# Optimization experiments

Hardware: AMD Instinct MI355X
Metric: run time of the kernel (lower is better)

Reference implementation:

```python
import jax, jax.numpy as jnp
from jax import lax
import numpy as np

D_MODEL = 1024
BATCH = 4
SEQ = 8192
DEPTH = 2

HEAD_DIM = 64
FOX_HEADS = 8
RET_HEADS = 8
FOX_WIDTH = FOX_HEADS * HEAD_DIM
RET_WIDTH = RET_HEADS * HEAD_DIM
EVEN_MIX_WIDTH = FOX_WIDTH + RET_WIDTH
FOX_Q_BLOCK = 128
RET_CHUNK = 128
EVEN_SIZES = (FOX_WIDTH, FOX_WIDTH, FOX_WIDTH, FOX_HEADS, RET_WIDTH, RET_WIDTH, RET_WIDTH, EVEN_MIX_WIDTH)
EVEN_IN = sum(EVEN_SIZES)
EVEN_SPLITS = tuple(int(v) for v in np.cumsum(EVEN_SIZES)[:-1])
NSA_HEADS = 16
NSA_KV_GROUPS = 4
NSA_HEADS_PER_GROUP = NSA_HEADS // NSA_KV_GROUPS
NSA_WIDTH = NSA_HEADS * HEAD_DIM
NSA_KV_WIDTH = NSA_KV_GROUPS * HEAD_DIM
N_BRANCH = 3
CMP_BLOCK = 32
CMP_STRIDE = 16
CMP_HIDDEN = 256
SLC_BLOCK = 64
SLC_TOPK = 16
WINDOW = 512
NSA_Q_BLOCK = 64
ODD_SIZES = (NSA_WIDTH,) + (NSA_KV_WIDTH,) * 6 + (NSA_HEADS * N_BRANCH, NSA_WIDTH)
ODD_IN = sum(ODD_SIZES)
ODD_SPLITS = tuple(int(v) for v in np.cumsum(ODD_SIZES)[:-1])

RMS_EPS = 1e-6
GN_EPS = 1e-5
NEG = -1e30
FORCE_BONUS = 1e6


def rms_norm(x, g):
    xf = x.astype(jnp.float32)
    y = xf * lax.rsqrt(jnp.mean(xf * xf, axis=-1, keepdims=True) + RMS_EPS)
    return (y * g.astype(jnp.float32)).astype(x.dtype)


def masked_softmax(s, mask):
    s = jnp.where(mask, s, NEG)
    p = jax.nn.softmax(s, axis=-1)
    return jnp.where(mask, p, 0.0)


def alibi_slopes(n):
    return jnp.asarray(2.0 ** (-8.0 * (np.arange(n) + 1) / n), jnp.float32)


def fox_attention(q, k, v, f_logit):
    B, S, H, d = q.shape
    nb = S // FOX_Q_BLOCK
    scale = d ** -0.5
    c = jnp.cumsum(jax.nn.log_sigmoid(f_logit.astype(jnp.float32)), axis=1)
    c_h = c.transpose(0, 2, 1)
    kh = k.transpose(0, 2, 1, 3)
    vh = v.transpose(0, 2, 1, 3)
    qb = q.reshape(B, nb, FOX_Q_BLOCK, H, d).transpose(1, 0, 3, 2, 4)
    cb = c.reshape(B, nb, FOX_Q_BLOCK, H).transpose(1, 0, 3, 2)
    key_pos = jnp.arange(S)

    def block(args):
        qi, ci, bi = args
        t = bi * FOX_Q_BLOCK + jnp.arange(FOX_Q_BLOCK)
        s = jnp.einsum('bhqd,bhkd->bhqk', qi, kh).astype(jnp.float32) * scale
        s = s + ci[..., None] - c_h[:, :, None, :]
        p = masked_softmax(s, key_pos[None, :] <= t[:, None])
        return jnp.einsum('bhqk,bhkd->bhqd', p.astype(vh.dtype), vh)

    o = lax.map(block, (qb, cb, jnp.arange(nb)))
    return o.transpose(1, 0, 3, 2, 4).reshape(B, S, H, d)


def retention_decays(n_heads, chunk):
    lg = np.log(1.0 - 2.0 ** (-5.0 - np.arange(n_heads)))
    i = np.arange(chunk)
    diff = i[:, None] - i[None, :]
    inner = np.where(diff[None] >= 0, np.exp(lg[:, None, None] * np.maximum(diff, 0)[None]), 0.0)
    cross = np.exp(lg[:, None] * (i[None, :] + 1))
    kdec = np.exp(lg[:, None] * (chunk - 1 - i)[None, :])
    cdec = np.exp(lg * chunk)
    return (jnp.asarray(inner, jnp.float32), jnp.asarray(cross, jnp.float32),
            jnp.asarray(kdec, jnp.float32), jnp.asarray(cdec, jnp.float32))


def retention(q, k, v):
    B, S, H, d = q.shape
    n = S // RET_CHUNK
    inner, cross, kdec, cdec = retention_decays(H, RET_CHUNK)

    def chunks(a):
        return a.astype(jnp.float32).reshape(B, n, RET_CHUNK, H, d).transpose(1, 0, 3, 2, 4)

    qc, kc, vc = chunks(q), chunks(k) * (d ** -0.5), chunks(v)

    def step(state, xs):
        qi, ki, vi = xs
        a = jnp.einsum('bhid,bhjd->bhij', qi, ki) * inner
        o = jnp.einsum('bhij,bhje->bhie', a, vi) + jnp.einsum('bhid,bhde->bhie', qi, state) * cross[None, :, :, None]
        state = state * cdec[None, :, None, None] + jnp.einsum('bhjd,bhje->bhde', ki * kdec[None, :, :, None], vi)
        return state, o

    _, o = lax.scan(step, jnp.zeros((B, H, d, d), jnp.float32), (qc, kc, vc))
    o = o.transpose(1, 0, 3, 2, 4).reshape(B, S, H, d)
    mu = jnp.mean(o, axis=-1, keepdims=True)
    var = jnp.mean(jnp.square(o - mu), axis=-1, keepdims=True)
    return ((o - mu) * lax.rsqrt(var + GN_EPS)).reshape(B, S, H * d)


def even_layer(x, norm_g, w_in, b_f, gn_g, w_out):
    B, S, _ = x.shape
    h = rms_norm(x, norm_g)
    u = h @ w_in
    q_f, k_f, v_f, f_l, q_r, k_r, v_r, z = jnp.split(u, EVEN_SPLITS, axis=-1)
    hd = lambda a, n: a.reshape(B, S, n, HEAD_DIM)
    o_f = fox_attention(hd(q_f, FOX_HEADS), hd(k_f, FOX_HEADS), hd(v_f, FOX_HEADS), f_l + b_f)
    o_f = o_f.reshape(B, S, FOX_WIDTH)
    o_r = (retention(hd(q_r, RET_HEADS), hd(k_r, RET_HEADS), hd(v_r, RET_HEADS)) * gn_g).astype(x.dtype)
    y = jnp.concatenate([o_f, o_r], axis=-1) * jax.nn.silu(z)
    return x + y @ w_out


def compress_blocks(a, idx, pe, w1, w2):
    B = a.shape[0]
    nc, l = idx.shape
    ab = a[:, idx] + pe[None, None, :, None, :]
    ab = ab.transpose(0, 1, 3, 2, 4).reshape(B, nc, NSA_KV_GROUPS, l * HEAD_DIM)
    return jax.nn.silu(ab @ w1) @ w2


def nsa_attention(q, kc, vc, ks, vs, kw, vw, gate_logit, pe_k, pe_v, wk1, wk2, wv1, wv2):
    B, S, H, d = q.shape
    G, Hg, QB = NSA_KV_GROUPS, NSA_HEADS_PER_GROUP, NSA_Q_BLOCK
    scale = d ** -0.5
    dtype = q.dtype
    nc = (S - CMP_BLOCK) // CMP_STRIDE + 1
    idx = np.arange(nc)[:, None] * CMP_STRIDE + np.arange(CMP_BLOCK)[None, :]
    cmp_end = jnp.asarray(idx[:, -1], jnp.int32)
    k_cmp = compress_blocks(kc, idx, pe_k, wk1, wk2)
    v_cmp = compress_blocks(vc, idx, pe_v, wv1, wv2)
    ns = S // SLC_BLOCK
    topk = min(SLC_TOPK, ns)
    c0 = np.arange(nc)[:, None] * CMP_STRIDE
    s0 = np.arange(ns)[None, :] * SLC_BLOCK
    overlap = np.clip(np.minimum(c0 + CMP_BLOCK, s0 + SLC_BLOCK) - np.maximum(c0, s0), 0, None)
    cmp_to_slc = jnp.asarray(overlap / CMP_STRIDE, jnp.float32)
    slopes = alibi_slopes(H).reshape(G, Hg)[None, :, :, None, None]
    ks_g = ks.transpose(0, 2, 1, 3)
    vs_g = vs.transpose(0, 2, 1, 3)
    kw_pad = jnp.pad(kw, ((0, 0), (WINDOW, 0), (0, 0), (0, 0)))
    vw_pad = jnp.pad(vw, ((0, 0), (WINDOW, 0), (0, 0), (0, 0)))
    nqb = S // QB
    qb = q.reshape(B, nqb, QB, G, Hg, d).transpose(1, 0, 2, 3, 4, 5)
    gb = gate_logit.reshape(B, nqb, QB, G, Hg, N_BRANCH).transpose(1, 0, 2, 3, 4, 5)
    b_idx = jnp.arange(B)[:, None, None, None]
    g_idx = jnp.arange(G)[None, :, None, None]
    blk = jnp.arange(ns)

    def block(args):
        qi, gi, bi = args
        t = bi * QB + jnp.arange(QB)
        s = jnp.einsum('bqghd,bcgd->bghqc', qi, k_cmp).astype(jnp.float32) * scale
        s = s - slopes * (t[:, None] - cmp_end[None, :]).astype(jnp.float32)
        p_cmp = masked_softmax(s, cmp_end[None, :] <= t[:, None])
        o_cmp = jnp.einsum('bghqc,bcgd->bqghd', p_cmp.astype(dtype), v_cmp)
        imp = p_cmp.sum(axis=2) @ cmp_to_slc
        cur = t // SLC_BLOCK
        valid = blk[None, :] * SLC_BLOCK <= t[:, None]
        forced = (blk[None, :] == 0) | (blk[None, :] == cur[:, None]) | (blk[None, :] == cur[:, None] - 1)
        score = jnp.where(valid, imp + jnp.where(forced, FORCE_BONUS, 0.0), NEG)
        _, sel = lax.top_k(score, topk)
        tok = (sel[..., None] * SLC_BLOCK + jnp.arange(SLC_BLOCK)).reshape(B, G, QB, topk * SLC_BLOCK)
        k_sel = ks_g[b_idx, g_idx, tok]
        v_sel = vs_g[b_idx, g_idx, tok]
        s = jnp.einsum('bqghd,bgqld->bghql', qi, k_sel).astype(jnp.float32) * scale
        s = s - slopes * (t[None, None, :, None] - tok).astype(jnp.float32)[:, :, None]
        p = masked_softmax(s, (tok <= t[None, None, :, None])[:, :, None])
        o_slc = jnp.einsum('bghql,bgqld->bqghd', p.astype(dtype), v_sel)
        start = bi * QB
        k_win = lax.dynamic_slice_in_dim(kw_pad, start, QB + WINDOW, axis=1)
        v_win = lax.dynamic_slice_in_dim(vw_pad, start, QB + WINDOW, axis=1)
        sp = start - WINDOW + jnp.arange(QB + WINDOW)
        wmask = (sp[None, :] <= t[:, None]) & (sp[None, :] > t[:, None] - WINDOW) & (sp[None, :] >= 0)
        s = jnp.einsum('bqghd,bkgd->bghqk', qi, k_win).astype(jnp.float32) * scale
        s = s - slopes * (t[:, None] - sp[None, :]).astype(jnp.float32)
        p = masked_softmax(s, wmask)
        o_win = jnp.einsum('bghqk,bkgd->bqghd', p.astype(dtype), v_win)
        g = jax.nn.sigmoid(gi.astype(jnp.float32)).astype(dtype)
        return g[..., 0:1] * o_cmp + g[..., 1:2] * o_slc + g[..., 2:3] * o_win

    o = lax.map(block, (qb, gb, jnp.arange(nqb)))
    return o.transpose(1, 0, 2, 3, 4, 5).reshape(B, S, H * d)


def odd_layer(x, norm_g, w_in, b_gate, pe_k, pe_v, wk1, wk2, wv1, wv2, w_out):
    B, S, _ = x.shape
    h = rms_norm(x, norm_g)
    u = h @ w_in
    q, kc, vc, ks, vs, kw, vw, gl, z = jnp.split(u, ODD_SPLITS, axis=-1)
    kv = lambda a: a.reshape(B, S, NSA_KV_GROUPS, HEAD_DIM)
    gl = (gl + b_gate).reshape(B, S, NSA_HEADS, N_BRANCH)
    o = nsa_attention(q.reshape(B, S, NSA_HEADS, HEAD_DIM), kv(kc), kv(vc), kv(ks), kv(vs), kv(kw), kv(vw),
                      gl, pe_k, pe_v, wk1, wk2, wv1, wv2)
    return x + (o * jax.nn.silu(z)) @ w_out


def setup_inputs(seed: int = 0) -> dict:
    key = jax.random.key(seed)
    ks = jax.random.split(key, 24)
    ne = (DEPTH + 1) // 2
    no = DEPTH // 2
    nrm = lambda k, shape, sc: jax.random.normal(k, shape, jnp.float32) * sc
    fan_cmp = CMP_BLOCK * HEAD_DIM
    return {
        "x": nrm(ks[0], (BATCH, SEQ, D_MODEL), 1.0),
        "even_norm_g": 1.0 + nrm(ks[1], (ne, D_MODEL), 0.05),
        "even_w_in": nrm(ks[2], (ne, D_MODEL, EVEN_IN), D_MODEL ** -0.5),
        "even_b_f": 1.0 + nrm(ks[3], (ne, FOX_HEADS), 0.1),
        "even_gn_g": 1.0 + nrm(ks[4], (ne, RET_WIDTH), 0.05),
        "even_w_out": nrm(ks[5], (ne, EVEN_MIX_WIDTH, D_MODEL), EVEN_MIX_WIDTH ** -0.5),
        "odd_norm_g": 1.0 + nrm(ks[6], (no, D_MODEL), 0.05),
        "odd_w_in": nrm(ks[7], (no, D_MODEL, ODD_IN), D_MODEL ** -0.5),
        "odd_b_gate": nrm(ks[8], (no, NSA_HEADS * N_BRANCH), 0.1),
        "odd_pe_k": nrm(ks[9], (no, CMP_BLOCK, HEAD_DIM), 0.1),
        "odd_pe_v": nrm(ks[10], (no, CMP_BLOCK, HEAD_DIM), 0.1),
        "odd_wk1": nrm(ks[11], (no, fan_cmp, CMP_HIDDEN), fan_cmp ** -0.5),
        "odd_wk2": nrm(ks[12], (no, CMP_HIDDEN, HEAD_DIM), CMP_HIDDEN ** -0.5),
        "odd_wv1": nrm(ks[13], (no, fan_cmp, CMP_HIDDEN), fan_cmp ** -0.5),
        "odd_wv2": nrm(ks[14], (no, CMP_HIDDEN, HEAD_DIM), CMP_HIDDEN ** -0.5),
        "odd_w_out": nrm(ks[15], (no, NSA_WIDTH, D_MODEL), NSA_WIDTH ** -0.5),
        "final_g": 1.0 + nrm(ks[16], (D_MODEL,), 0.05),
    }


# ... rest of the reference not shown
```

## Files before the change

### kernel.hip

```cpp
#include <hip/hip_runtime.h>
#include <hip/hip_cooperative_groups.h>
#include <stdint.h>
#include <stdio.h>
namespace cg = cooperative_groups;

typedef unsigned short u16;
typedef short bf16x8 __attribute__((ext_vector_type(8)));
typedef short bf16x4 __attribute__((ext_vector_type(4)));
typedef float f32x4 __attribute__((ext_vector_type(4)));

#ifndef ONE_LAUNCH
#define ONE_LAUNCH 1
#endif

#define MTOK 32768
#define SEQ 8192
#define DM 1024
#define LDQ 3072
#define LOG2E 1.4426950408889634f
#define TS 72
#define IMPS 132
#define LDS_BYTES 147520
#define NTHR 512
#define NWAVE 8
// ... 51 lines not shown
__device__ __forceinline__ int opqs(int v) { asm volatile("" : "+s"(v)); return v; }
#define TIDX opq(p.pad * 64 + (int)__lane_id())
#define BIDX opqs((int)blockIdx.x)
#define MFMA(a, b, c) __builtin_amdgcn_mfma_f32_16x16x32_bf16((a), (b), (c), 0, 0, 0)

__device__ __forceinline__ void rms_rows(const Params& p, const float* __restrict__ x, const float* __restrict__ g, u16* __restrict__ h) {
  const int lane = TIDX & 63, wave = TIDX >> 6;
  for (int row = BIDX * NWAVE + wave; row < MTOK; row += gridDim.x * NWAVE) {
    const float4* xr = (const float4*)(x + (size_t)row * DM);
    float4 v[4];
    float ss = 0.f;
#pragma unroll
    for (int i = 0; i < 4; ++i) {
      v[i] = xr[lane + 64 * i];
      ss += v[i].x * v[i].x + v[i].y * v[i].y + v[i].z * v[i].z + v[i].w * v[i].w;
    }
#pragma unroll
    for (int o = 32; o >= 1; o >>= 1) ss += __shfl_xor(ss, o);
    const float rstd = rsqrtf(ss * (1.f / DM) + 1e-6f);
#pragma unroll
    for (int i = 0; i < 4; ++i) {
      float4 gg = ((const float4*)g)[lane + 64 * i];
      uint2 o;
      o.x = pack2(v[i].x * rstd * gg.x, v[i].y * rstd * gg.y);
      o.y = pack2(v[i].z * rstd * gg.z, v[i].w * rstd * gg.w);
      *(uint2*)(h + (size_t)row * DM + (lane + 64 * i) * 4) = o;
    }
  }
}

__device__ __forceinline__ void rms_rows_fl(const Params& p, float* ldsf) {
  const float* __restrict__ x = p.x; const float* __restrict__ g = p.e_ng;
  u16* __restrict__ h = (u16*)(p.ws + WS_HBF);
  float* __restrict__ fl = (float*)(p.ws + WS_FLOG);
  const int tid = TIDX, lane = tid & 63, wave = tid >> 6;
  for (int i = tid; i < 8 * DM; i += NTHR) { const int j = i >> 10, k = i & 1023; ldsf[i] = g[k] * p.e_win[(size_t)k * 4104 + 1536 + j]; }
  __syncthreads();
  for (int row = BIDX * NWAVE + wave; row < MTOK; row += gridDim.x * NWAVE) {
    const float4* xr = (const float4*)(x + (size_t)row * DM);
    float4 v[4];
    float ss = 0.f;
#pragma unroll
    for (int i = 0; i < 4; ++i) {
      v[i] = xr[lane + 64 * i];
      ss += v[i].x * v[i].x + v[i].y * v[i].y + v[i].z * v[i].z + v[i].w * v[i].w;
    }
#pragma unroll
    for (int o = 32; o >= 1; o >>= 1) ss += __shfl_xor(ss, o);
    const float rstd = rsqrtf(ss * (1.f / DM) + 1e-6f);
#pragma unroll
    for (int i = 0; i < 4; ++i) {
      float4 gg = ((const float4*)g)[lane + 64 * i];
      uint2 o;
      o.x = pack2(v[i].x * rstd * gg.x, v[i].y * rstd * gg.y);
      o.y = pack2(v[i].z * rstd * gg.z, v[i].w * rstd * gg.w);
      *(uint2*)(h + (size_t)row * DM + (lane + 64 * i) * 4) = o;
    }
    float myf = 0.f;
#pragma unroll
    for (int j = 0; j < 8; ++j) {
      float d = 0.f;
#pragma unroll
      for (int i = 0; i < 4; ++i) {
        const float4 w4 = *(const float4*)(ldsf + j * DM + (lane + 64 * i) * 4);
        d += v[i].x * w4.x + v[i].y * w4.y + v[i].z * w4.z + v[i].w * w4.w;
      }
#pragma unroll
      for (int o = 32; o >= 1; o >>= 1) d += __shfl_xor(d, o);
      if (lane == j) myf = d * rstd;
    }
    if (lane < 8) fl[(size_t)row * 8 + lane] = myf;
  }
}

__device__ __forceinline__ int map_col(int MAP, int n) {
  if (MAP == 0) {
    if (n < 1024) return n;
    if (n < 2048) return n + 520;
    if (n < 3072) return n + 1032;
    if (n < 3584) return n - 2048;
    if (n < 4096) return n - 1016;
    if (n < 4104) return n - 2560;
    return -1;
  } else if (MAP == 1) {
    if (n < 1792) return n;
    if (n < 2048) return n + 256;
    if (n < 3072) return n + 560;
    if (n < 3328) return n - 1280;
    if (n < 3584) return n - 1024;
    if (n < 3632) return n - 1024;
    return -1;
  } else if (MAP == 2) {
    return n;
  }
  return n;
}

__device__ __forceinline__ void conv_t(const Params& p, u16* __restrict__ dst, const float* __restrict__ src, int K, int nsrc, int ndst, int MAP) {
  const int total = ndst * (K >> 3);
  for (int id = BIDX * NTHR + TIDX; id < total; id += gridDim.x * NTHR) {
    const int n = id % ndst, kc = id / ndst;
    const int sc = map_col(MAP, n);
    float v[8];
#pragma unroll
    for (int i = 0; i < 8; ++i) v[i] = (sc >= 0 && sc < nsrc) ? src[(size_t)(kc * 8 + i) * nsrc + sc] : 0.f;
    uint4 o;
    o.x = pack2(v[0], v[1]); o.y = pack2(v[2], v[3]); o.z = pack2(v[4], v[5]); o.w = pack2(v[6], v[7]);
    *(uint4*)(dst + (size_t)n * K + kc * 8) = o;
  }
}

__device__ __forceinline__ void pe_partial(const Params& p) {
  float* part = (float*)(p.ws + WS_PEP);
  for (int task = BIDX; task < 32; task += gridDim.x) {
    const int kv = task >> 4, kc = task & 15, n = TIDX;
    if (n >= 256) continue;
    const float* pe = kv ? p.o_pev : p.o_pek;
    const float* w1 = kv ? p.o_wv1 : p.o_wk1;
    float acc = 0.f;
#pragma unroll 16
    for (int k = kc * 128; k < kc * 128 + 128; ++k) acc += pe[k] * w1[(size_t)k * 256 + n];
    part[(kv * 16 + kc) * 256 + n] = acc;
  }
}

#define GST (512 * TS)
template <bool swapped>
__device__ __forceinline__ void gemm_compute(const u16* cur, f32x4 (&acc)[8][4], int wpa, int wpb, int l16, int gk) {
  const u16* sA = cur + (wpa * 128 + l16) * TS + gk * 8;
  const u16* sB = cur + (256 + wpb * 64 + l16) * TS + gk * 8;
#pragma unroll 1
  for (int kk = 0; kk < 2; ++kk) {
    bf16x8 fa[8], fb[4];
#pragma unroll
    for (int i = 0; i < 8; ++i) fa[i] = *(const bf16x8*)(sA + i * 16 * TS + kk * 32);
#pragma unroll
    for (int j = 0; j < 4; ++j) fb[j] = *(const bf16x8*)(sB + j * 16 * TS + kk * 32);
    if (swapped) {
#pragma unroll
      for (int i = 0; i < 8; ++i)
#pragma unroll
        for (int j = 0; j < 4; ++j) acc[i][j] = MFMA(fb[j], fa[i], acc[i][j]);
    } else {
#pragma unroll
      for (int i = 0; i < 8; ++i)
#pragma unroll
        for (int j = 0; j < 4; ++j) acc[i][j] = MFMA(fa[i], fb[j], acc[i][j]);
    }
  }
}
template <bool swapped>
__device__ __forceinline__ void gemm_mainloop(const Params& p, const u16* __restrict__ Ab, const uint32_t (&pa)[4], const u16* __restrict__ Bb,
                                              const uint32_t (&pb)[4], int a_kstride, int nk,
                                              u16* lds, f32x4 (&acc)[8][4]) {
  const int tid = TIDX, lane = tid & 63, wave = tid >> 6;
  const int l16 = lane & 15, gk = lane >> 4;
  const int wpa = wave >> 2, wpb = wave & 3;
  const int woff = (tid >> 3) * TS + (tid & 7) * 8;
  uint4 ra0, ra1, ra2, ra3, rb0, rb1, rb2, rb3;
#define G_LD(kidx) { const u16* Ap_ = Ab + (size_t)(kidx) * a_kstride; const u16* Bp_ = Bb + (size_t)(kidx) * 64;   \
    ra0 = *(const uint4*)(Ap_ + pa[0]); ra1 = *(const uint4*)(Ap_ + pa[1]); ra2 = *(const uint4*)(Ap_ + pa[2]); ra3 = *(const uint4*)(Ap_ + pa[3]); \
    rb0 = *(const uint4*)(Bp_ + pb[0]); rb1 = *(const uint4*)(Bp_ + pb[1]); rb2 = *(const uint4*)(Bp_ + pb[2]); rb3 = *(const uint4*)(Bp_ + pb[3]); }
#define G_ST(D) { u16* D_ = (D) + woff;                                                                               \
    *(uint4*)(D_) = ra0; *(uint4*)(D_ + 64 * TS) = ra1; *(uint4*)(D_ + 128 * TS) = ra2; *(uint4*)(D_ + 192 * TS) = ra3;  \
    *(uint4*)(D_ + 256 * TS) = rb0; *(uint4*)(D_ + 320 * TS) = rb1; *(uint4*)(D_ + 384 * TS) = rb2; *(uint4*)(D_ + 448 * TS) = rb3; }
  G_LD(0)
  __syncthreads();
  G_ST(lds)
  __syncthreads();
#pragma unroll
  for (int i = 0; i < 8; ++i)
#pragma unroll
    for (int j = 0; j < 4; ++j) acc[i][j] = (f32x4){0.f, 0.f, 0.f, 0.f};
#pragma unroll 1
  for (int ks = 0; ks < nk; ++ks) {
    const bool more = (ks + 1 < nk);
    if (more) G_LD(ks + 1)
    gemm_compute<swapped>(lds + (ks & 1) * GST, acc, wpa, wpb, l16, gk);
    if (more) G_ST(lds + ((ks + 1) & 1) * GST)
    __syncthreads();
  }
#undef G_LD
#undef G_ST
}
#define GEMM_OFFS(rowstrideA, rowstrideB)                                   \
  uint32_t pa[4], pb[4];                                                    \
  _Pragma("unroll") for (int i = 0; i < 4; ++i) {                           \
    pa[i] = (uint32_t)((tid >> 3) + 64 * i) * (rowstrideA) + (tid & 7) * 8; \
    pb[i] = (uint32_t)((tid >> 3) + 64 * i) * (rowstrideB) + (tid & 7) * 8; \
  }

__device__ __forceinline__ void gemm_inproj(const Params& p, int layer, u16* lds, int part) {
  const u16* A = (const u16*)(p.ws + WS_HBF);
  const u16* Bt = (const u16*)(p.ws + (layer ? WS_WT1 : WS_WT0));
  u16* QK = (u16*)(p.ws + WS_QK);
  u16* VT = (u16*)(p.ws + WS_VT);
  float* F = (float*)(p.ws + (layer ? WS_GL : WS_FLOG));
  const int NT = layer ? 14 : 16;
  const int seg_trans_end = layer ? 28 : 32;
  const int nvalidF = layer ? 48 : 8, ldf = layer ? 48 : 8;
  const int tid = TIDX, lane = tid & 63, wave = tid >> 6, l16 = lane & 15, gk = lane >> 4;
  const int wpa = wave >> 2, wpb = wave & 3;
  const int bid = BIDX, xcd = bid & 7, nloc = (int)gridDim.x >> 3;
  const int qbeg = part ? bid - 64 : (bid >> 3), qend = part ? (bid >= 64 ? 128 : -(1 << 20)) : 16 * NT, qstep = part ? (int)gridDim.x - 64 : nloc;
  for (int q = qbeg; q < qend; q += qstep) {
    const int mt = part ? q : xcd * 16 + q / NT, nt = part ? NT : q % NT;
    const int m0 = mt * 256, n0 = nt * 256;
    const int mw = m0 + wpa * 128, nw = n0 + wpb * 64;
    const int seg = nw >> 7;
    int mode;
    if (seg < 24) mode = (layer == 0 && seg >= 12 && seg < 16) ? 2 : 0;
    else if (seg < seg_trans_end) mode = 1;
    else if (seg == seg_trans_end) mode = 3;
    else mode = 4;
    const int seg0 = nt * 2;
    const bool swapped = !((seg0 >= 24 && seg0 < seg_trans_end) || (layer == 0 && seg0 >= 12 && seg0 < 16));
    GEMM_OFFS(DM, DM)
    f32x4 acc[8][4];
    if (swapped) gemm_mainloop<true>(p, A + (size_t)m0 * DM, pa, Bt + (size_t)n0 * DM, pb, 64, 16, lds, acc);
    else gemm_mainloop<false>(p, A + (size_t)m0 * DM, pa, Bt + (size_t)n0 * DM, pb, 64, 16, lds, acc);
    const float* ssq_g = (const float*)(p.ws + WS_SSQ);
    if (mode == 0 || mode == 3) {
#pragma unroll
      for (int i = 0; i < 8; ++i) {
        const int m = mw + i * 16 + l16;
        const float rs = layer ? rsqrtf(ssq_g[m] * (1.f / DM) + 1e-6f) : 1.f;
#pragma unroll
        for (int j = 0; j < 4; ++j) {
          const int n = nw + j * 16 + gk * 4;
          const float a0 = acc[i][j][0] * rs, a1 = acc[i][j][1] * rs, a2 = acc[i][j][2] * rs, a3 = acc[i][j][3] * rs;
          if (mode == 0) {
            uint2 o; o.x = pack2(a0, a1); o.y = pack2(a2, a3);
            *(uint2*)(QK + (size_t)m * LDQ + n) = o;
          } else {
            const int nn = n - seg * 128;
            if (nn < nvalidF) *(float4*)(F + (size_t)m * ldf + nn) = (float4){a0, a1, a2, a3};
          }
        }
      }
    } else if (mode == 1 || mode == 2) {
#pragma unroll
      for (int i = 0; i < 8; ++i) {
        const int m = mw + i * 16 + gk * 4;
        float rs0 = 1.f, rs1 = 1.f, rs2 = 1.f, rs3 = 1.f;
        if (layer) {
          const float4 q4 = *(const float4*)(ssq_g + m);
          rs0 = rsqrtf(q4.x * (1.f / DM) + 1e-6f); rs1 = rsqrtf(q4.y * (1.f / DM) + 1e-6f);
          rs2 = rsqrtf(q4.z * (1.f / DM) + 1e-6f); rs3 = rsqrtf(q4.w * (1.f / DM) + 1e-6f);
        }
#pragma unroll
        for (int j = 0; j < 4; ++j) {
          const int n = nw + j * 16 + l16;
          const float a0 = acc[i][j][0] * rs0, a1 = acc[i][j][1] * rs1, a2 = acc[i][j][2] * rs2, a3 = acc[i][j][3] * rs3;
          if (mode == 1) {
            const int trow = n - 3072;
            uint2 o; o.x = pack2(a0, a1); o.y = pack2(a2, a3);
            *(uint2*)(VT + (size_t)trow * MTOK + m) = o;
          } else {
            const int trow = n - 512;
            const int h = (nw - 1536) >> 6;
            const float lg2 = log1pf(-exp2f(-5.f - (float)h)) * LOG2E;
            const float lane_dec = 0.125f * ex2(lg2 * (float)(127 - gk * 4));
            QK[(size_t)(m + 0) * LDQ + n] = f2bf(a0); QK[(size_t)(m + 1) * LDQ + n] = f2bf(a1);
            QK[(size_t)(m + 2) * LDQ + n] = f2bf(a2); QK[(size_t)(m + 3) * LDQ + n] = f2bf(a3);
            const float s0 = a0 * lane_dec * ex2(lg2 * (float)(-(i * 16 + 0))), s1 = a1 * lane_dec * ex2(lg2 * (float)(-(i * 16 + 1)));
            const float s2 = a2 * lane_dec * ex2(lg2 * (float)(-(i * 16 + 2))), s3 = a3 * lane_dec * ex2(lg2 * (float)(-(i * 16 + 3)));
            uint2 o; o.x = pack2(s0, s1); o.y = pack2(s2, s3);
            *(uint2*)(VT + (size_t)trow * MTOK + m) = o;
          }
        }
      }
    }
  }
}

__device__ __forceinline__ void gemm_outproj(const Params& p, int layer, u16* lds) {
  const u16* A = (const u16*)(p.ws + WS_Y);
  const u16* Bt = (const u16*)(p.ws + (layer ? WS_WO1 : WS_WO0));
  const float* res = layer ? p.out : p.x;
  float* out = p.out;
  u16* hb_out = (u16*)(p.ws + WS_HBF);
  float* ssq_g = (float*)(p.ws + WS_SSQ);
  const int tid = TIDX, lane = tid & 63, wave = tid >> 6, l16 = lane & 15, gk = lane >> 4;
  const int wpa = wave >> 2, wpb = wave & 3;
  const int bid = BIDX, xcd = bid & 7, nloc = (int)gridDim.x >> 3;
  for (int q = bid >> 3; q < 16 * 4; q += nloc) {
    const int mt = xcd * 16 + (q >> 2), nt = q & 3;
    const int m0 = mt * 256, n0 = nt * 256;
    GEMM_OFFS(DM, DM)
    f32x4 acc[8][4];
    gemm_mainloop<true>(p, A + (size_t)m0 * DM, pa, Bt + (size_t)n0 * DM, pb, 64, 16, lds, acc);
    const int tid2 = TIDX, lane2 = tid2 & 63, wave2 = tid2 >> 6, l16b = lane2 & 15, gkb = lane2 >> 4;
    const int mw = m0 + (wave2 >> 2) * 128, nw = n0 + (wave2 & 3) * 64;
#pragma unroll
    for (int i = 0; i < 8; ++i) {
      const int m = mw + i * 16 + l16b;
      float sq = 0.f;
#pragma unroll
      for (int j = 0; j < 4; ++j) {
        const int n = nw + j * 16 + gkb * 4;
        const float4 r = *(const float4*)(res + (size_t)m * DM + n);
        const float4 v = (float4){r.x + acc[i][j][0], r.y + acc[i][j][1], r.z + acc[i][j][2], r.w + acc[i][j][3]};
        *(float4*)(out + (size_t)m * DM + n) = v;
        if (layer == 0) {
          const float4 gg = *(const float4*)(p.o_ng + n);
          uint2 hb; hb.x = pack2(v.x * gg.x, v.y * gg.y); hb.y = pack2(v.z * gg.z, v.w * gg.w);
          *(uint2*)(hb_out + (size_t)m * DM + n) = hb;
          sq += v.x * v.x + v.y * v.y + v.z * v.z + v.w * v.w;
        }
      }
      if (layer == 0) {
        sq += __shfl_xor(sq, 16); sq += __shfl_xor(sq, 32);
        if (gkb == 0) atomicAdd(ssq_g + m, sq);
      }
    }
  }
}

__device__ __forceinline__ void gemm_cmp2_tile(const Params& p, u16* lds, int kv, int mt) {
  const int tid = TIDX, lane = tid & 63, wave = tid >> 6, l16 = lane & 15, gk = lane >> 4;
  const int wpa = wave >> 2, wpb = wave & 3;
  {
    const int m0 = mt * 256;
    const u16* A = (const u16*)(p.ws + WS_HC) + (size_t)kv * 8192 * 256;
    const u16* Bt = (const u16*)(p.ws + (kv ? WS_W2V : WS_W2K));
    GEMM_OFFS(256, 256)
    f32x4 acc[8][4];
    const bool swapped = (kv == 0);
    if (swapped) gemm_mainloop<true>(p, A + (size_t)m0 * 256, pa, Bt, pb, 64, 4, lds, acc);
    else gemm_mainloop<false>(p, A + (size_t)m0 * 256, pa, Bt, pb, 64, 4, lds, acc);
    const int mw = m0 + wpa * 128, nw = wpb * 64;
    if (swapped) {
      u16* kc_ = (u16*)(p.ws + WS_KCMP);
#pragma unroll
      for (int i = 0; i < 8; ++i)
#pragma unroll
        for (int j = 0; j < 4; ++j) {
          const int n = nw + j * 16 + gk * 4;
          const int m = mw + i * 16 + l16;
          if (n < 64) {
            uint2 o; o.x = pack2(acc[i][j][0], acc[i][j][1]); o.y = pack2(acc[i][j][2], acc[i][j][3]);
            *(uint2*)(kc_ + (size_t)m * 64 + n) = o;
          }
        }
      if (wpb == 0) {
        float mxn = 0.f;
#pragma unroll
        for (int i = 0; i < 8; ++i) {
          float ss = 0.f;
#pragma unroll
          for (int j = 0; j < 4; ++j) ss += acc[i][j][0] * acc[i][j][0] + acc[i][j][1] * acc[i][j][1] + acc[i][j][2] * acc[i][j][2] + acc[i][j][3] * acc[i][j][3];
          ss += __shfl_xor(ss, 16); ss += __shfl_xor(ss, 32);
          mxn = fmaxf(mxn, ss);
        }
#pragma unroll
        for (int o2 = 1; o2 <= 8; o2 <<= 1) mxn = fmaxf(mxn, __shfl_xor(mxn, o2));
        if (lane == 0) atomicMax((uint32_t*)(p.ws + WS_KMAX) + 16 + ((mw >> 9) & 3), __float_as_uint(mxn));
      }
    } else {
      u16* vt = (u16*)(p.ws + WS_VCMPT);
#pragma unroll
      for (int i = 0; i < 8; ++i)
#pragma unroll
        for (int j = 0; j < 4; ++j) {
          const int m = mw + i * 16 + gk * 4;
          const int n = nw + j * 16 + l16;
          if (n < 64) {
            uint2 o; o.x = pack2(acc[i][j][0], acc[i][j][1]); o.y = pack2(acc[i][j][2], acc[i][j][3]);
            *(uint2*)(vt + (size_t)(m >> 9) * 32768 + (size_t)n * 512 + (m & 511)) = o;
          }
        }
    }
  }
}

__device__ __forceinline__ void gemm_cmp1(const Params& p, u16* lds) {
  const u16* U = (const u16*)(p.ws + WS_QK);
  const float* peb = (const float*)(p.ws + WS_PEB);
  const int tid = TIDX, lane = tid & 63, wave = tid >> 6, l16 = lane & 15, gk = lane >> 4;
  const int wpa = wave >> 2, wpb = wave & 3;
  for (int tile = BIDX; tile < 64; tile += gridDim.x) {
    const int kv = tile >> 5, mt = tile & 31;
    const int m0 = mt * 256;
    const u16* Bt = (const u16*)(p.ws + (kv ? WS_W1V : WS_W1K));
    u16* Hc = (u16*)(p.ws + WS_HC) + (size_t)kv * 8192 * 256;
    uint32_t pa[4], pb[4];
#pragma unroll
    for (int i = 0; i < 4; ++i) {
      const int row = (tid >> 3) + 64 * i, kc = tid & 7;
      const int r = m0 + row, bg = r >> 9, cc = r & 511, b = bg >> 2, g = bg & 3;
      int tok0 = cc * 16; if (tok0 > SEQ - 32) tok0 = SEQ - 32;
      pa[i] = (uint32_t)(b * SEQ + tok0) * LDQ + 1024 + kv * 256 + g * 64 + kc * 8;
      pb[i] = (uint32_t)row * 2048 + kc * 8;
    }
    f32x4 acc[8][4];
    gemm_mainloop<true>(p, U, pa, Bt, pb, LDQ, 32, lds, acc);
    const int tid2 = TIDX, lane2 = tid2 & 63, wave2 = tid2 >> 6;
    const int mw = m0 + (wave2 >> 2) * 128, nw = (wave2 & 3) * 64;
#pragma unroll
    for (int i = 0; i < 8; ++i)
#pragma unroll
      for (int j = 0; j < 4; ++j) {
        const int n = nw + j * 16 + (lane2 >> 4) * 4;
        const int m = mw + i * 16 + (lane2 & 15);
        const float4 bb = *(const float4*)(peb + kv * 256 + n);
        float v0 = silu_f(acc[i][j][0] + bb.x), v1 = silu_f(acc[i][j][1] + bb.y);
        float v2 = silu_f(acc[i][j][2] + bb.z), v3 = silu_f(acc[i][j][3] + bb.w);
        if ((m & 511) == 511) { v0 = v1 = v2 = v3 = 0.f; }
        uint2 o; o.x = pack2(v0, v1); o.y = pack2(v2, v3);
        *(uint2*)(Hc + (size_t)m * 256 + n) = o;
      }
    __threadfence_block();
    __syncthreads();
    gemm_cmp2_tile(p, lds, kv, mt);
  }
}

#define TILE_LD(R, src, stride) { R##0 = *(const uint4*)((src) + (long)(tid >> 3) * (stride) + (tid & 7) * 8); }
#define TILE_ST(dst, R) { *(uint4*)((dst) + (tid >> 3) * TS + (tid & 7) * 8) = R##0; }
#define VPOS(c) ((((c) >> 2) * 32) + ((2 * ((c) & 1)) * 8) + ((((c) & 3) >> 1) * 4))
#define TILE_STV_(dst, val) { const int c_ = tid & 7; u16* d_ = (dst) + (tid >> 3) * TS + VPOS(c_); \
    *(uint2*)(d_) = make_uint2((val).x, (val).y); *(uint2*)(d_ + 8) = make_uint2((val).z, (val).w); }
#define TILE_STV(dst, R) TILE_STV_(dst, R##0)
__device__ __forceinline__ void qk_tile(const u16* sK, const bf16x8 (&q)[2], f32x4 (&s)[4], int l16, int gk) {
#pragma unroll
  for (int kt = 0; kt < 4; ++kt) s[kt] = (f32x4){0.f, 0.f, 0.f, 0.f};
#pragma unroll
  for (int ks = 0; ks < 2; ++ks)
#pragma unroll
    for (int kt = 0; kt < 4; ++kt) {
      bf16x8 kf = *(const bf16x8*)(sK + (kt * 16 + l16) * TS + ks * 32 + gk * 8);
      s[kt] = MFMA(kf, q[ks], s[kt]);
    }
}
__device__ __forceinline__ void pv_tile(const u16* sV, const float (&pp)[4][4], f32x4 (&o)[4], int l16, int gk) {
  bf16x8 pf[2];
#pragma unroll
  for (int ks2 = 0; ks2 < 2; ++ks2) {
    uint4 t;
    t.x = pack2(pp[2 * ks2][0], pp[2 * ks2][1]); t.y = pack2(pp[2 * ks2][2], pp[2 * ks2][3]);
    t.z = pack2(pp[2 * ks2 + 1][0], pp[2 * ks2 + 1][1]); t.w = pack2(pp[2 * ks2 + 1][2], pp[2 * ks2 + 1][3]);
    pf[ks2] = *(bf16x8*)&t;
  }
#pragma unroll
// ... 540 lines not shown
      uint32_t* selw = (uint32_t*)imp;
      if ((l16 & 3) == 0) selw[qi * 4 + (l16 >> 2)] = wd;
      uint32_t uq = wd; uq |= __shfl_xor(uq, 16); uq |= __shfl_xor(uq, 32);
      if (gk == 0 && (l16 & 3) == 0) atomicOr(&umask[l16 >> 2], uq);
    }
    __syncthreads();
    const uint32_t* selq = (const uint32_t*)imp + (16 * qt + l16) * 4;
    const uint32_t sel0 = selq[0], sel1 = selq[1], sel2 = selq[2], sel3 = selq[3];
    uint32_t wun0 = sel0, wun1 = sel1, wun2 = sel2, wun3 = sel3;
#pragma unroll
    for (int o = 1; o <= 8; o <<= 1) { wun0 |= __shfl_xor(wun0, o); wun1 |= __shfl_xor(wun1, o); wun2 |= __shfl_xor(wun2, o); wun3 |= __shfl_xor(wun3, o); }
    int nsl = 0;
    {
      const uint32_t u0 = umask[0], u1 = umask[1], u2 = umask[2], u3 = umask[3];
      nsl = __popc(u0) + __popc(u1) + __popc(u2) + __popc(u3);
      if (tid < 128) {
        const uint32_t uw = tid < 32 ? u0 : tid < 64 ? u1 : tid < 96 ? u2 : u3;
        if ((uw >> (tid & 31)) & 1u) {
          int pos = __popc(uw & ((1u << (tid & 31)) - 1u));
          if (tid >= 32) pos += __popc(u0);
          if (tid >= 64) pos += __popc(u1);
          if (tid >= 96) pos += __popc(u2);
          ulist[pos] = tid;
        }
      }
    }
    __syncthreads();
#pragma unroll
    for (int dt = 0; dt < 4; ++dt) {
      uint2 o2; o2.x = pack2(acc[dt][0], acc[dt][1]); o2.y = pack2(acc[dt][2], acc[dt][3]);
      totl[dt * 64] = o2;
    }
#pragma unroll 1
    for (int br = 1; br < 3; ++br) {
      m = -1e30f; l = 0.f;
#pragma unroll
      for (int dt = 0; dt < 4; ++dt) acc[dt] = (f32x4){0.f, 0.f, 0.f, 0.f};
      int wfirst = ((t0 - 511) >> 6) << 6; if (wfirst < 0) wfirst = 0;
      const int nt = (br == 1) ? nsl : ((qb * 64 - wfirst) >> 6) + 1;
      const int ngrp = (nt + 3) >> 2;
      const u16* kb = U + (size_t)b * SEQ * LDQ + (br == 1 ? 1536 : 1792) + g * 64;
      const u16* vb = VT + (size_t)((br == 1 ? 0 : 256) + g * 64) * MTOK + (size_t)b * SEQ;
#define SRC_S0(i) ((br == 1) ? ulist[nt - 1 - (i)] * 64 : wfirst + 64 * (nt - 1 - (i)))
#define BR_LD(k, i) if ((i) < nt) { const int s_ = SRC_S0(i); LD1(k, kb + (size_t)s_ * LDQ, LDQ, vb + s_, MTOK) }
      BR_LD(0, 0) BR_LD(1, 1) BR_LD(2, 2) BR_LD(3, 3)
#pragma unroll 1
      for (int gi = 0; gi < ngrp; ++gi) {
        const int ib = gi * 4;
        __syncthreads();
        if (ib < nt) ST1(0) if (ib + 1 < nt) ST1(1) if (ib + 2 < nt) ST1(2) if (ib + 3 < nt) ST1(3)
        __syncthreads();
        if (gi + 1 < ngrp) { BR_LD(0, ib + 4) BR_LD(1, ib + 5) BR_LD(2, ib + 6) BR_LD(3, ib + 7) }
#pragma unroll 1
        for (int k = 0; k < 4; ++k) {
          const int i = ib + k;
          if (i < nt) {
            const int s0 = SRC_S0(i);
            bool wsel = true, ls = true;
            int wl = 512;
            if (br == 1) {
              const int j = s0 >> 6, jw = j >> 5, jb = j & 31;
              const uint32_t ww = jw == 0 ? wun0 : jw == 1 ? wun1 : jw == 2 ? wun2 : wun3;
              const uint32_t sw = jw == 0 ? sel0 : jw == 1 ? sel1 : jw == 2 ? sel2 : sel3;
              wsel = (ww >> jb) & 1u; ls = (sw >> jb) & 1u; wl = BIG;
            }
            if (wsel) {
              const int dminw = tq0w - (s0 + 63);
              if (dminw > 0 && slope2 * (float)dminw > (br == 1 ? T_slc : T_win)) wsel = false;
            }
            if (wsel) {
              const int tq0 = t0 + 16 * qt;
              const bool interior = (s0 + 63 <= tq0) && (br == 1 || s0 + 512 > tq0 + 15);
              if (interior) nsa_tile_interior(SLOT(k), SLOT(k) + 64 * TS, q, acc, m, l, slope2, sk, t, s0, ls, lane);
              else nsa_tile<2>(SLOT(k), SLOT(k) + 64 * TS, q, acc, m, l, slope2, g1, t, s0, 1, wl, ls, imp_row, 0, carry, lane);
            }
          }
        }
      }
      {
        float lt = l; lt += __shfl_xor(lt, 16); lt += __shfl_xor(lt, 32);
        const float gt = sigmoid_f(GL[mrow * 48 + h * 3 + br] + p.o_bg[h * 3 + br]);
        const float sc = lt > 0.f ? gt / lt : 0.f;
#pragma unroll
        for (int dt = 0; dt < 4; ++dt) {
          const uint2 pv = totl[dt * 64];
          const float r0 = bf2f(pv.x & 0xffff) + acc[dt][0] * sc, r1 = bf2f(pv.x >> 16) + acc[dt][1] * sc;
          const float r2 = bf2f(pv.y & 0xffff) + acc[dt][2] * sc, r3 = bf2f(pv.y >> 16) + acc[dt][3] * sc;
          if (br == 1) {
            uint2 o2; o2.x = pack2(r0, r1); o2.y = pack2(r2, r3);
            totl[dt * 64] = o2;
          } else {
            const int col = h * 64 + dt * 16 + gk * 4;
            const uint2 zz = *(const uint2*)(U + mrow * LDQ + 2048 + col);
            const float z0 = bf2f(zz.x & 0xffff), z1 = bf2f(zz.x >> 16), z2 = bf2f(zz.y & 0xffff), z3 = bf2f(zz.y >> 16);
            uint2 ov;
            ov.x = pack2(r0 * silu_f(z0), r1 * silu_f(z1));
            ov.y = pack2(r2 * silu_f(z2), r3 * silu_f(z3));
            *(uint2*)(Y + mrow * DM + col) = ov;
          }
        }
      }
    }
#undef SLOT
#undef LD1
#undef ST1
#undef CMP_LD
#undef SRC_S0
#undef BR_LD
  }
}

__device__ __forceinline__ void final_norm(const Params& p) {
  const int lane = TIDX & 63, wave = TIDX >> 6;
  for (int row = BIDX * NWAVE + wave; row < MTOK; row += gridDim.x * NWAVE) {
    float4* xr = (float4*)(p.out + (size_t)row * DM);
    float4 v[4];
    float ss = 0.f;
#pragma unroll
    for (int i = 0; i < 4; ++i) {
      v[i] = xr[lane + 64 * i];
      ss += v[i].x * v[i].x + v[i].y * v[i].y + v[i].z * v[i].z + v[i].w * v[i].w;
    }
#pragma unroll
    for (int o = 32; o >= 1; o >>= 1) ss += __shfl_xor(ss, o);
    const float rstd = rsqrtf(ss * (1.f / DM) + 1e-6f);
#pragma unroll
    for (int i = 0; i < 4; ++i) {
      const float4 gg = ((const float4*)p.fin_g)[lane + 64 * i];
      xr[lane + 64 * i] = (float4){v[i].x * rstd * gg.x, v[i].y * rstd * gg.y, v[i].z * rstd * gg.z, v[i].w * rstd * gg.w};
    }
  }
}

#define XB_XCNT(j)  (64 * (j))
#define XB_XSUB(j)  (1024 + 64 * (j))
#define XB_XGEN(j)  (2048 + 64 * (j))
#define XB_TOP      3072
#define XB_TOPGEN   3136
#define XB_WORDS    3200
#define LAS __attribute__((address_space(3)))
__device__ __forceinline__ unsigned xb_ld(unsigned* q) { return __hip_atomic_load(q, __ATOMIC_RELAXED, __HIP_MEMORY_SCOPE_AGENT); }
__device__ __forceinline__ unsigned xb_add(unsigned* q, unsigned v) { return __hip_atomic_fetch_add(q, v, __ATOMIC_RELAXED, __HIP_MEMORY_SCOPE_AGENT); }
__device__ __forceinline__ unsigned xb_xcc_id() { return (unsigned)__builtin_amdgcn_s_getreg((3 << 11) | 20) & 0xFu; }
__device__ __forceinline__ void grid_bar(const Params& p, unsigned xcc, volatile unsigned* st) {
  asm volatile("s_waitcnt vmcnt(0)" ::: "memory");
  __syncthreads();
  if (TIDX == 0) {
    unsigned* bar = (unsigned*)(p.ws + WS_BAR);
    __builtin_amdgcn_s_waitcnt(0);
    unsigned nloc = st[0], nx = st[1];
    if (nloc == 0u) {
      const unsigned G = gridDim.x;
      for (;;) {
        unsigned sum = 0u, cnt = 0u, mine = 0u;
#pragma unroll
        for (unsigned j = 0; j < 16; ++j) { const unsigned c = xb_ld(&bar[XB_XCNT(j)]); sum += c; cnt += (c > 0u) ? 1u : 0u; mine = (j == xcc) ? c : mine; }
        nloc = mine; nx = cnt;
        if (sum == G) break;
        __builtin_amdgcn_s_sleep(1);
      }
      st[0] = nloc; st[1] = nx;
    }
    const unsigned old = xb_add(&bar[XB_XSUB(xcc)], 1u);
    const unsigned gen = old / nloc;
    if (old + 1u == (gen + 1u) * nloc) {
      __builtin_amdgcn_fence(__ATOMIC_RELEASE, "agent");
      asm volatile("s_waitcnt vmcnt(0)" ::: "memory");
      const unsigned og = xb_add(&bar[XB_TOP], 1u);
      const unsigned tg = og / nx;
      if (og + 1u == (tg + 1u) * nx) xb_add(&bar[XB_TOPGEN], 1u);
      else while (xb_ld(&bar[XB_TOPGEN]) == tg) __builtin_amdgcn_s_sleep(1);
      __builtin_amdgcn_fence(__ATOMIC_ACQUIRE, "agent");
      xb_add(&bar[XB_XGEN(xcc)], 1u);
      asm volatile("s_waitcnt vmcnt(0)" ::: "memory");
    } else {
      while (xb_ld(&bar[XB_XGEN(xcc)]) == gen) __builtin_amdgcn_s_sleep(1);
      __builtin_amdgcn_fence(__ATOMIC_ACQUIRE, "agent");
      asm volatile("s_waitcnt vmcnt(0)" ::: "memory");
    }
  }
  __syncthreads();
}

__device__ __forceinline__ void nsa_knorm(const Params& p) {
  if (BIDX < 64) return;
  const u16* U = (const u16*)(p.ws + WS_QK);
  uint32_t* km = (uint32_t*)(p.ws + WS_KMAX);
  const int tid = TIDX, lane = tid & 63, wave = tid >> 6;
  float mx = 0.f;
  for (int row = (BIDX - 64) * NWAVE + wave; row < MTOK; row += (gridDim.x - 64) * NWAVE) {
    const uint4 v = *(const uint4*)(U + (size_t)row * LDQ + 1536 + lane * 8);
    const float a0 = bf2f(v.x & 0xffff), a1 = bf2f(v.x >> 16), a2 = bf2f(v.y & 0xffff), a3 = bf2f(v.y >> 16);
    const float a4 = bf2f(v.z & 0xffff), a5 = bf2f(v.z >> 16), a6 = bf2f(v.w & 0xffff), a7 = bf2f(v.w >> 16);
    float ss = a0 * a0 + a1 * a1 + a2 * a2 + a3 * a3 + a4 * a4 + a5 * a5 + a6 * a6 + a7 * a7;
    ss += __shfl_xor(ss, 1); ss += __shfl_xor(ss, 2); ss += __shfl_xor(ss, 4);
    mx = fmaxf(mx, ss);
  }
  if ((lane & 7) == 0) atomicMax(&km[8 + (lane >> 3)], __float_as_uint(mx));
}

__global__ void __launch_bounds__(NTHR, 2) mega(Params p_in) {
  Params p = p_in;
  p.pad = __builtin_amdgcn_readfirstlane((int)threadIdx.x >> 6);
  extern __shared__ __attribute__((aligned(16))) unsigned char lds_raw[];
  u16* lds = (u16*)lds_raw;
  const unsigned xcc = xb_xcc_id();
  volatile unsigned* bst = (volatile unsigned*)(lds_raw + 147456);
  if (threadIdx.x < 2) bst[threadIdx.x] = 0u;
  if (p_in.coop && threadIdx.x == 0) (void)xb_add((unsigned*)(p_in.ws + WS_BAR) + XB_XCNT(xcc), 1u);
  __syncthreads();
  cg::grid_group grid = cg::this_grid();
  if (p_in.coop == 2) grid.sync();
#define PH_ON(k) (p.ph_lo <= (k) && (k) <= p.ph_hi)
#define PH_SYNC(k) if (p.coop && p.ph_lo <= (k) && (k) < p.ph_hi) grid_bar(p, xcc, bst);
  if (PH_ON(0)) {
    rms_rows_fl(p, (float*)lds);
    conv_t(p, (u16*)(p.ws + WS_WT0), p.e_win, 1024, 4104, 4352, 0);
    conv_t(p, (u16*)(p.ws + WS_WT1), p.o_win, 1024, 3632, 3840, 1);
    conv_t(p, (u16*)(p.ws + WS_WO0), p.e_wout, 1024, 1024, 1024, 2);
    conv_t(p, (u16*)(p.ws + WS_WO1), p.o_wout, 1024, 1024, 1024, 2);
    conv_t(p, (u16*)(p.ws + WS_W1K), p.o_wk1, 2048, 256, 256, 2);
    conv_t(p, (u16*)(p.ws + WS_W1V), p.o_wv1, 2048, 256, 256, 2);
    conv_t(p, (u16*)(p.ws + WS_W2K), p.o_wk2, 256, 64, 256, 2);
    conv_t(p, (u16*)(p.ws + WS_W2V), p.o_wv2, 256, 64, 256, 2);
    pe_partial(p);
    if (BIDX == 0 && TIDX < 32) ((uint32_t*)(p.ws + WS_KMAX))[TIDX] = 0u;
    for (int i = BIDX * NTHR + TIDX; i < MTOK; i += gridDim.x * NTHR) ((float*)(p.ws + WS_SSQ))[i] = 0.f;
  }
  PH_SYNC(0)
  if (PH_ON(1)) gemm_inproj(p, 0, lds, 0);
  PH_SYNC(1)
  if (PH_ON(2)) {
    fox_scan(p, (float*)lds); ret_stepA(p); fox_knorm(p);
    if (BIDX == gridDim.x - 1) {
      for (int i = TIDX; i < 512; i += NTHR) {
        const float* part = (const float*)(p.ws + WS_PEP);
        float sum = 0.f;
        for (int kc = 0; kc < 16; ++kc) sum += part[((i >> 8) * 16 + kc) * 256 + (i & 255)];
        ((float*)(p.ws + WS_PEB))[i] = sum;
      }
    }
  }
  PH_SYNC(2)
  if (PH_ON(3)) { ret_stepB(p); fox_phase(p, lds); }
  PH_SYNC(3)
  if (PH_ON(4)) ret_stepC(p, lds);
  PH_SYNC(4)
  if (PH_ON(5)) gemm_outproj(p, 0, lds);
  PH_SYNC(5)
  if (PH_ON(7)) gemm_inproj(p, 1, lds, 0);
  PH_SYNC(7)
  if (PH_ON(8)) { gemm_cmp1(p, lds); gemm_inproj(p, 1, lds, 1); nsa_knorm(p); }
  PH_SYNC(8)
  if (PH_ON(10)) nsa_phase(p, lds);
  PH_SYNC(10)
  if (PH_ON(11)) gemm_outproj(p, 1, lds);
  PH_SYNC(11)
  if (PH_ON(12)) final_norm(p);
}

extern "C" void kernel_launch(void* const* d_in, const int* in_sizes, int n_in, void* d_out, int out_size, void* d_ws,
                              size_t ws_size, hipStream_t stream) {
  static int grid_blocks = 0;
  if (!grid_blocks) {
    int dev = 0, cus = 0, per_cu = 0;
    hipGetDevice(&dev);
    hipDeviceGetAttribute(&cus, hipDeviceAttributeMultiprocessorCount, dev);
    hipFuncSetAttribute((const void*)mega, hipFuncAttributeMaxDynamicSharedMemorySize, LDS_BYTES);
    hipOccupancyMaxActiveBlocksPerMultiprocessor(&per_cu, (const void*)mega, NTHR, LDS_BYTES);
    if (per_cu < 1) per_cu = 1;
    if (per_cu > 1) per_cu = 1;
    grid_blocks = cus * per_cu;
    (void)hipGetLastError();
  }
  Params p{};
  p.x = (const float*)d_in[0]; p.e_ng = (const float*)d_in[1]; p.e_win = (const float*)d_in[2];
  p.e_bf = (const float*)d_in[3]; p.e_gn = (const float*)d_in[4]; p.e_wout = (const float*)d_in[5];
  p.o_ng = (const float*)d_in[6]; p.o_win = (const float*)d_in[7]; p.o_bg = (const float*)d_in[8];
  p.o_pek = (const float*)d_in[9]; p.o_pev = (const float*)d_in[10]; p.o_wk1 = (const float*)d_in[11];
  p.o_wk2 = (const float*)d_in[12]; p.o_wv1 = (const float*)d_in[13]; p.o_wv2 = (const float*)d_in[14];
  p.o_wout = (const float*)d_in[15]; p.fin_g = (const float*)d_in[16];
  p.out = (float*)d_out; p.ws = (unsigned char*)d_ws;
#if ONE_LAUNCH
  p.ph_lo = 0; p.ph_hi = NPHASE - 1; p.coop = 1;
  (void)hipMemsetAsync((unsigned char*)d_ws + WS_BAR, 0, 16384, stream);
  void* args[] = {&p};
  hipError_t e = hipLaunchCooperativeKernel((const void*)mega, dim3(grid_blocks), dim3(NTHR), args, LDS_BYTES, stream);
  if (e != hipSuccess) fprintf(stderr, "cooperative launch failed: %s (grid %d)\n", hipGetErrorString(e), grid_blocks);
#else
  for (int ph = 0; ph < NPHASE; ++ph) {
    p.ph_lo = ph; p.ph_hi = ph; p.coop = 0;
    hipLaunchKernelGGL(mega, dim3(grid_blocks), dim3(NTHR), LDS_BYTES, stream, p);
  }
#endif
}
```

Measured before the change: 2.279 ms.

## Prefetch next GEMM tile across tiles and map tiles by physical XCD rank

The GEMM mainloop can now prefetch the first K-slice of the block's next output tile during the last K step of the current one. The next tile then starts primed and skips its prologue global load and two barriers. The in-projection and out-projection tile loops also take the XCD id and per-XCD rank recorded by the grid barrier's arrival counting, when available, instead of assuming blockIdx mod 8 equals the XCD, to improve L2 locality of A rows. This adds shared-state dependencies on barrier bookkeeping (bst[2], bst[3]), and the epilogue must not overwrite the primed LDS buffer.

Measured after the change: 2.268 ms. No clear change (-0.5%).

```diff
diff --git a/kernel.hip b/kernel.hip
--- a/kernel.hip
+++ b/kernel.hip
@@ -227,7 +227,8 @@
 template <bool swapped>
 __device__ __forceinline__ void gemm_mainloop(const Params& p, const u16* __restrict__ Ab, const uint32_t (&pa)[4], const u16* __restrict__ Bb,
                                               const uint32_t (&pb)[4], int a_kstride, int nk,
-                                              u16* lds, f32x4 (&acc)[8][4]) {
+                                              u16* lds, f32x4 (&acc)[8][4],
+                                              bool primed = false, const u16* __restrict__ Abn = nullptr, const u16* __restrict__ Bbn = nullptr) {
   const int tid = TIDX, lane = tid & 63, wave = tid >> 6;
   const int l16 = lane & 15, gk = lane >> 4;
   const int wpa = wave >> 2, wpb = wave & 3;
@@ -239,18 +240,24 @@
 #define G_ST(D) { u16* D_ = (D) + woff;                                                                               \
     *(uint4*)(D_) = ra0; *(uint4*)(D_ + 64 * TS) = ra1; *(uint4*)(D_ + 128 * TS) = ra2; *(uint4*)(D_ + 192 * TS) = ra3;  \
     *(uint4*)(D_ + 256 * TS) = rb0; *(uint4*)(D_ + 320 * TS) = rb1; *(uint4*)(D_ + 384 * TS) = rb2; *(uint4*)(D_ + 448 * TS) = rb3; }
-  G_LD(0)
-  __syncthreads();
-  G_ST(lds)
-  __syncthreads();
+  if (!primed) {
+    G_LD(0)
+    __syncthreads();
+    G_ST(lds)
+    __syncthreads();
+  }
 #pragma unroll
   for (int i = 0; i < 8; ++i)
 #pragma unroll
     for (int j = 0; j < 4; ++j) acc[i][j] = (f32x4){0.f, 0.f, 0.f, 0.f};
 #pragma unroll 1
   for (int ks = 0; ks < nk; ++ks) {
-    const bool more = (ks + 1 < nk);
-    if (more) G_LD(ks + 1)
+    const bool last = (ks + 1 == nk);
+    const bool more = !last || (Abn != nullptr);
+    if (more) {
+      if (!last) G_LD(ks + 1)
+      else { const u16* Ab = Abn; const u16* Bb = Bbn; G_LD(0) }
+    }
     gemm_compute<swapped>(lds + (ks & 1) * GST, acc, wpa, wpb, l16, gk);
     if (more) G_ST(lds + ((ks + 1) & 1) * GST)
     __syncthreads();
@@ -276,11 +283,21 @@
   const int nvalidF = layer ? 48 : 8, ldf = layer ? 48 : 8;
   const int tid = TIDX, lane = tid & 63, wave = tid >> 6, l16 = lane & 15, gk = lane >> 4;
   const int wpa = wave >> 2, wpb = wave & 3;
-  const int bid = BIDX, xcd = bid & 7, nloc = (int)gridDim.x >> 3;
-  const int qbeg = part ? bid - 64 : (bid >> 3), qend = part ? (bid >= 64 ? 128 : -(1 << 20)) : 16 * NT, qstep = part ? (int)gridDim.x - 64 : nloc;
+  const int bid = BIDX;
+  int xcd = bid & 7, nloc = (int)gridDim.x >> 3, lrank = bid >> 3;
+  { const uint4 cw = *(const uint4*)((const unsigned char*)lds + 147456);
+    const int c0 = __builtin_amdgcn_readfirstlane((int)cw.x), c1 = __builtin_amdgcn_readfirstlane((int)cw.y);
+    const int c2 = __builtin_amdgcn_readfirstlane((int)cw.z), c3 = __builtin_amdgcn_readfirstlane((int)cw.w);
+    if (c1 == 8 && c0 * 8 == (int)gridDim.x) { xcd = c3; lrank = c2; } }
+  const int qbeg = part ? bid - 64 : lrank, qend = part ? (bid >= 64 ? 128 : -(1 << 20)) : 16 * NT, qstep = part ? (int)gridDim.x - 64 : nloc;
+  bool primed = false;
   for (int q = qbeg; q < qend; q += qstep) {
     const int mt = part ? q : xcd * 16 + q / NT, nt = part ? NT : q % NT;
     const int m0 = mt * 256, n0 = nt * 256;
+    const int qn = q + qstep;
+    const bool has_next = (part == 0) && (qn < qend);
+    const u16* Abn = has_next ? A + (size_t)((xcd * 16 + qn / NT) * 256) * DM : nullptr;
+    const u16* Bbn = has_next ? Bt + (size_t)((qn % NT) * 256) * DM : nullptr;
     const int mw = m0 + wpa * 128, nw = n0 + wpb * 64;
     const int seg = nw >> 7;
     int mode;
@@ -292,8 +309,9 @@
     const bool swapped = !((seg0 >= 24 && seg0 < seg_trans_end) || (layer == 0 && seg0 >= 12 && seg0 < 16));
     GEMM_OFFS(DM, DM)
     f32x4 acc[8][4];
-    if (swapped) gemm_mainloop<true>(p, A + (size_t)m0 * DM, pa, Bt + (size_t)n0 * DM, pb, 64, 16, lds, acc);
-    else gemm_mainloop<false>(p, A + (size_t)m0 * DM, pa, Bt + (size_t)n0 * DM, pb, 64, 16, lds, acc);
+    if (swapped) gemm_mainloop<true>(p, A + (size_t)m0 * DM, pa, Bt + (size_t)n0 * DM, pb, 64, 16, lds, acc, primed, Abn, Bbn);
+    else gemm_mainloop<false>(p, A + (size_t)m0 * DM, pa, Bt + (size_t)n0 * DM, pb, 64, 16, lds, acc, primed, Abn, Bbn);
+    primed = has_next;
     const float* ssq_g = (const float*)(p.ws + WS_SSQ);
     if (mode == 0 || mode == 3) {
 #pragma unroll
@@ -358,13 +376,24 @@
   float* ssq_g = (float*)(p.ws + WS_SSQ);
   const int tid = TIDX, lane = tid & 63, wave = tid >> 6, l16 = lane & 15, gk = lane >> 4;
   const int wpa = wave >> 2, wpb = wave & 3;
-  const int bid = BIDX, xcd = bid & 7, nloc = (int)gridDim.x >> 3;
-  for (int q = bid >> 3; q < 16 * 4; q += nloc) {
+  const int bid = BIDX;
+  int xcd = bid & 7, nloc = (int)gridDim.x >> 3, lrank = bid >> 3;
+  { const uint4 cw = *(const uint4*)((const unsigned char*)lds + 147456);
+    const int c0 = __builtin_amdgcn_readfirstlane((int)cw.x), c1 = __builtin_amdgcn_readfirstlane((int)cw.y);
+    const int c2 = __builtin_amdgcn_readfirstlane((int)cw.z), c3 = __builtin_amdgcn_readfirstlane((int)cw.w);
+    if (c1 == 8 && c0 * 8 == (int)gridDim.x) { xcd = c3; lrank = c2; } }
+  bool primed = false;
+  for (int q = lrank; q < 16 * 4; q += nloc) {
     const int mt = xcd * 16 + (q >> 2), nt = q & 3;
     const int m0 = mt * 256, n0 = nt * 256;
+    const int qn = q + nloc;
+    const bool has_next = qn < 16 * 4;
+    const u16* Abn = has_next ? A + (size_t)((xcd * 16 + (qn >> 2)) * 256) * DM : nullptr;
+    const u16* Bbn = has_next ? Bt + (size_t)((qn & 3) * 256) * DM : nullptr;
     GEMM_OFFS(DM, DM)
     f32x4 acc[8][4];
-    gemm_mainloop<true>(p, A + (size_t)m0 * DM, pa, Bt + (size_t)n0 * DM, pb, 64, 16, lds, acc);
+    gemm_mainloop<true>(p, A + (size_t)m0 * DM, pa, Bt + (size_t)n0 * DM, pb, 64, 16, lds, acc, primed, Abn, Bbn);
+    primed = has_next;
     const int tid2 = TIDX, lane2 = tid2 & 63, wave2 = tid2 >> 6, l16b = lane2 & 15, gkb = lane2 >> 4;
     const int mw = m0 + (wave2 >> 2) * 128, nw = n0 + (wave2 & 3) * 64;
 #pragma unroll
@@ -1211,10 +1240,10 @@
     if (nloc == 0u) {
       const unsigned G = gridDim.x;
       for (;;) {
-        unsigned sum = 0u, cnt = 0u, mine = 0u;
-#pragma unroll
-        for (unsigned j = 0; j < 16; ++j) { const unsigned c = xb_ld(&bar[XB_XCNT(j)]); sum += c; cnt += (c > 0u) ? 1u : 0u; mine = (j == xcc) ? c : mine; }
-        nloc = mine; nx = cnt;
+        unsigned sum = 0u, cnt = 0u, mine = 0u, below = 0u;
+#pragma unroll
+        for (unsigned j = 0; j < 16; ++j) { const unsigned c = xb_ld(&bar[XB_XCNT(j)]); sum += c; cnt += (c > 0u) ? 1u : 0u; mine = (j == xcc) ? c : mine; below += (j < xcc && c > 0u) ? 1u : 0u; }
+        nloc = mine; nx = cnt; st[3] = below;
         if (sum == G) break;
         __builtin_amdgcn_s_sleep(1);
       }
@@ -1265,8 +1294,9 @@
   u16* lds = (u16*)lds_raw;
   const unsigned xcc = xb_xcc_id();
   volatile unsigned* bst = (volatile unsigned*)(lds_raw + 147456);
-  if (threadIdx.x < 2) bst[threadIdx.x] = 0u;
-  if (p_in.coop && threadIdx.x == 0) (void)xb_add((unsigned*)(p_in.ws + WS_BAR) + XB_XCNT(xcc), 1u);
+  if (threadIdx.x < 4) bst[threadIdx.x] = 0u;
+  __syncthreads();
+  if (p_in.coop && threadIdx.x == 0) bst[2] = xb_add((unsigned*)(p_in.ws + WS_BAR) + XB_XCNT(xcc), 1u);
   __syncthreads();
   cg::grid_group grid = cg::this_grid();
   if (p_in.coop == 2) grid.sync();
```
